# Kernel optimization log

Measured on AMD Instinct MI355X. Metric: run time of the kernel, lower is better.

## Reference

```python
import math
import jax
import jax.numpy as jnp
from jax import lax
import numpy as np

D_MODEL = 1024
BATCH = 2
SEQ = 16384
DEPTH = 4

HEAD_DIM = 64
SB_HEADS = 4
GLA_HEADS = 4
GLA_KEY_DIM = 32
GLA_VAL_DIM = 64
GLA_LOW_RANK = 16
GLA_GATE_NORM = 16.0
GLA_CHUNK = 16
DN_HEADS = 4
DN_CONV = 4
DN_CHUNK = 64
DIL_HEADS = 4
DIL_PATTERNS = ((128, 1), (512, 4), (2048, 16))
DIL_BLOCK = 128
SB_BLOCK = 128
N_BRANCH = 4
BRANCH_WIDTH = 4 * HEAD_DIM
ROPE_THETA = 500000.0
ROT_DIM = HEAD_DIM // 4
D_FF = 4 * D_MODEL
EPS = 1e-6

IN_SIZES = (
    SB_HEADS * HEAD_DIM, SB_HEADS * HEAD_DIM, SB_HEADS * HEAD_DIM,
    GLA_HEADS * GLA_KEY_DIM, GLA_HEADS * GLA_KEY_DIM, GLA_HEADS * GLA_VAL_DIM, GLA_LOW_RANK, GLA_HEADS * GLA_VAL_DIM,
    3 * DN_HEADS * HEAD_DIM, DN_HEADS, DN_HEADS, DN_HEADS * HEAD_DIM,
    DIL_HEADS * HEAD_DIM, DIL_HEADS * HEAD_DIM, DIL_HEADS * HEAD_DIM,
    N_BRANCH * D_MODEL,
)
N_IN = sum(IN_SIZES)
IN_OFFSETS = tuple(int(o) for o in np.cumsum(IN_SIZES)[:-1])


def rms_norm(x, g):
    xf = x.astype(jnp.float32)
    y = xf * lax.rsqrt(jnp.mean(xf * xf, axis=-1, keepdims=True) + EPS)
    return (y * g.astype(jnp.float32)).astype(x.dtype)


def l2norm(x):
    xf = x.astype(jnp.float32)
    return xf * lax.rsqrt(jnp.sum(xf * xf, axis=-1, keepdims=True) + EPS)


def rope_partial(x, pos):
    half = ROT_DIM // 2
    inv_freq = ROPE_THETA ** (-jnp.arange(half, dtype=jnp.float32) / half)
    ang = pos.astype(jnp.float32)[:, None] * inv_freq[None, :]
    cos = jnp.cos(ang)[None, :, None, :]
    sin = jnp.sin(ang)[None, :, None, :]
    x1 = x[..., :half].astype(jnp.float32)
    x2 = x[..., half:ROT_DIM].astype(jnp.float32)
    rot = jnp.concatenate([x1 * cos - x2 * sin, x2 * cos + x1 * sin], axis=-1).astype(x.dtype)
    return jnp.concatenate([rot, x[..., ROT_DIM:]], axis=-1)


def _chunk(t, c):
    B, S = t.shape[:2]
    t = t.reshape(B, S // c, c, *t.shape[2:]).astype(jnp.float32)
    return jnp.moveaxis(t, [1, 3], [0, 2])


def _unchunk(t):
    nc, B, H, c, d = t.shape
    return jnp.moveaxis(t, [0, 2], [1, 3]).reshape(B, nc * c, H, d)


def causal_conv(x, w):
    K = w.shape[-1]
    rhs = w.T[:, None, :].astype(x.dtype)
    return lax.conv_general_dilated(x, rhs, window_strides=(1,), padding=[(K - 1, 0)],
                                    dimension_numbers=('NWC', 'WIO', 'NWC'), feature_group_count=x.shape[-1])


def stick_breaking_attention(q, k, v):
    B, S, H, dh = q.shape
    nb = S // SB_BLOCK
    scale = dh ** -0.5

    def blocks(t):
        return t.reshape(B, nb, SB_BLOCK, H, dh).transpose(1, 0, 3, 2, 4)

    qb, kb, vb = blocks(q), blocks(k), blocks(v)
    pq_np, pk_np = np.tril_indices(nb)
    pq = jnp.asarray(pq_np, dtype=jnp.int32)
    pk = jnp.asarray(pk_np, dtype=jnp.int32)
    r_idx = jnp.arange(SB_BLOCK, dtype=jnp.int32)
    later = (r_idx[:, None] > r_idx[None, :]).astype(jnp.float32)

    def pair(args):
        i, j = args
        z = jnp.einsum('bhqc,bhkc->bhqk', qb[i], kb[j]).astype(jnp.float32) * scale
        causal = (j * SB_BLOCK + r_idx)[None, :] < (i * SB_BLOCK + r_idx)[:, None]
        z = jnp.where(causal, z, -jnp.inf)
        sp = jax.nn.softplus(z)
        between = -jnp.einsum('bhqk,kc->bhqc', sp, later)
        w = jnp.exp(z - sp + between)
        o = jnp.einsum('bhqk,bhkc->bhqc', w, vb[j].astype(jnp.float32))
        return o, -jnp.sum(sp, axis=-1)

    o_all, r_all = lax.map(pair, (pq, pk))
    R = jnp.zeros((nb, nb, B, H, SB_BLOCK), jnp.float32).at[pq, pk].set(r_all)
    later_blocks = lax.cumsum(R, axis=1, reverse=True) - R
    factor = jnp.exp(later_blocks[pq, pk])
    out = jax.ops.segment_sum(factor[..., None] * o_all, pq, num_segments=nb)
    return out.transpose(1, 0, 3, 2, 4).reshape(B, S, H, dh).astype(v.dtype)


def gla_chunked(q, k, v, log_a):
    B, S, H, dk = q.shape
    dv = v.shape[-1]
    c = GLA_CHUNK
    qc, kc, vc = _chunk(q, c), _chunk(k, c), _chunk(v, c)
    b = jnp.cumsum(_chunk(log_a, c), axis=-2)
    causal = jnp.tril(jnp.ones((c, c), dtype=bool))
    decay = jnp.exp(jnp.where(causal[:, :, None], b[..., :, None, :] - b[..., None, :, :], -jnp.inf))
    scores = jnp.einsum('nbhic,nbhjc,nbhijc->nbhij', qc, kc, decay)
    o_intra = jnp.einsum('nbhij,nbhjd->nbhid', scores, vc)
    q_in = qc * jnp.exp(b)
    k_up = kc * jnp.exp(b[..., -1:, :] - b)
    a_last = jnp.exp(b[..., -1, :])

    def step(state, inp):
        q_i, k_i, v_i, a_i = inp
        o_i = jnp.einsum('bhic,bhcd->bhid', q_i, state)
        state = a_i[..., None] * state + jnp.einsum('bhic,bhid->bhcd', k_i, v_i)
        return state, o_i

    _, o_inter = lax.scan(step, jnp.zeros((B, H, dk, dv), jnp.float32), (q_in, k_up, vc, a_last))
    return _unchunk(o_intra + o_inter).astype(v.dtype)


def gla_branch(q, k, v, lr, r, w_lr2, b_lr, norm_g):
    B, S, H, dk = q.shape
    log_a = jax.nn.log_sigmoid((lr @ w_lr2 + b_lr).astype(jnp.float32)) / GLA_GATE_NORM
    o = gla_chunked(q * dk ** -0.5, k, v, log_a.reshape(B, S, H, dk))
    return rms_norm(o, norm_g) * jax.nn.silu(r)


def gated_delta_chunked(q, k, v, g, beta):
    B, S, H, dk = q.shape
    dv = v.shape[-1]
    c = DN_CHUNK
    qc, kc, vc = _chunk(q, c), _chunk(k, c), _chunk(v, c)
    bc = _chunk(beta, c)
    G = jnp.cumsum(_chunk(g, c), axis=-1)
    incl = jnp.tril(jnp.ones((c, c), dtype=bool))
    strict = jnp.tril(jnp.ones((c, c), dtype=bool), -1)
    decay = jnp.exp(jnp.where(incl, G[..., :, None] - G[..., None, :], -jnp.inf))
    kb = kc * bc[..., None]
    lower = jnp.where(strict, jnp.einsum('nbhic,nbhjc->nbhij', kb, kc) * decay, 0.0)
    rhs = jnp.concatenate([vc * bc[..., None], kb * jnp.exp(G)[..., None]], axis=-1)
    sol = lax.linalg.triangular_solve(jnp.eye(c, dtype=jnp.float32) + lower, rhs,
                                      left_side=True, lower=True, unit_diagonal=True)
    u, w = sol[..., :dv], sol[..., dv:]
    scores = jnp.where(incl, jnp.einsum('nbhic,nbhjc->nbhij', qc, kc) * decay, 0.0)
    q_in = qc * jnp.exp(G)[..., None]
    k_up = kc * jnp.exp(G[..., -1:] - G)[..., None]
    a_last = jnp.exp(G[..., -1])

    def step(state, inp):
        q_i, k_i, u_i, w_i, s_i, a_i = inp
        v_new = u_i - jnp.einsum('bhic,bhcd->bhid', w_i, state)
        o_i = jnp.einsum('bhic,bhcd->bhid', q_i, state) + jnp.einsum('bhij,bhjd->bhid', s_i, v_new)
        state = a_i[..., None, None] * state + jnp.einsum('bhic,bhid->bhcd', k_i, v_new)
        return state, o_i

    _, o = lax.scan(step, jnp.zeros((B, H, dk, dv), jnp.float32), (q_in, k_up, u, w, scores, a_last))
    return _unchunk(o).astype(v.dtype)


def deltanet_branch(qkv, a, b, gate, conv_w, a_log, dt_bias, norm_g):
    B, S, _ = qkv.shape
    qkv = jax.nn.silu(causal_conv(qkv, conv_w))
    q, k, v = [t.reshape(B, S, DN_HEADS, HEAD_DIM) for t in jnp.split(qkv, 3, axis=-1)]
    q = l2norm(q) * HEAD_DIM ** -0.5
    k = l2norm(k)
    beta = jax.nn.sigmoid(b.astype(jnp.float32))
    g = -jnp.exp(a_log.astype(jnp.float32)) * jax.nn.softplus(a.astype(jnp.float32) + dt_bias.astype(jnp.float32))
    o = gated_delta_chunked(q, k, v, g, beta)
    return rms_norm(o, norm_g) * jax.nn.silu(gate)


def dilated_pattern(q, k, v, dil, n_keys):
    B, S, H, dh = q.shape
    L = S // dil
    nb = -(-L // DIL_BLOCK)
    Lp = nb * DIL_BLOCK

    def strided(t):
        t = t.reshape(B, L, dil, H, dh).transpose(0, 2, 3, 1, 4)
        t = jnp.pad(t, ((0, 0), (0, 0), (0, 0), (0, Lp - L), (0, 0)))
        return t.reshape(B, dil, H, nb, DIL_BLOCK, dh)

    def with_prev(t):
        prev = jnp.pad(t[:, :, :, :-1], ((0, 0), (0, 0), (0, 0), (1, 0), (0, 0), (0, 0)))
        return jnp.concatenate([prev, t], axis=-2)

    qs = strided(q)
    kk = with_prev(strided(k))
    vv = with_prev(strided(v)).astype(jnp.float32)
    s = jnp.einsum('brhnqc,brhnkc->brhnqk', qs, kk).astype(jnp.float32) * HEAD_DIM ** -0.5
    qi = jnp.arange(DIL_BLOCK)[:, None]
    kj = jnp.arange(2 * DIL_BLOCK)[None, :]
    m = qi + DIL_BLOCK - kj
    key_n = jnp.arange(nb)[:, None, None] * DIL_BLOCK - DIL_BLOCK + kj[None]
    valid = (m >= 0) & (m <= n_keys) & (key_n >= 0)
    s = jnp.where(valid, s, -jnp.inf)
    mx = jnp.max(s, axis=-1)
    p = jnp.exp(s - mx[..., None])
    den = jnp.sum(p, axis=-1)
    num = jnp.einsum('brhnqk,brhnkc->brhnqc', p, vv)

    def unstrided(t):
        t = t.reshape(B, dil, H, Lp, *t.shape[5:])[:, :, :, :L]
        t = jnp.moveaxis(t, 3, 1)
        return t.reshape(B, S, H, *t.shape[4:])

    return unstrided(mx), unstrided(den), unstrided(num)


def dilated_branch(q, k, v, q_g, k_g):
    S = q.shape[1]
    pos = jnp.arange(S, dtype=jnp.int32)
    q = rope_partial(rms_norm(q, q_g), pos)
    k = rope_partial(rms_norm(k, k_g), pos)
    stats = [dilated_pattern(q, k, v, dil, window // dil) for window, dil in DIL_PATTERNS]
    mx = jnp.stack([st[0] for st in stats])
    den = jnp.stack([st[1] for st in stats])
    num = jnp.stack([st[2] for st in stats])
    w = jnp.exp(mx - jnp.max(mx, axis=0, keepdims=True))
    out = jnp.sum(w[..., None] * num, axis=0) / jnp.sum(w * den, axis=0)[..., None]
    return out.astype(v.dtype)


def hybrid_layer(x, g_mix, g_mlp, w_in, gla_w_lr2, gla_b_lr, gla_norm_g, dn_conv_w, dn_a_log, dn_dt_bias,
                 dn_norm_g, dil_q_g, dil_k_g, w_branch, w_out, w_mlp_in, w_mlp_out):
    B, S, _ = x.shape
    h = rms_norm(x, g_mix)
    (sb_q, sb_k, sb_v, gla_q, gla_k, gla_v, gla_lr, gla_r, dn_qkv, dn_a, dn_b, dn_gate,
     dil_q, dil_k, dil_v, gate_logits) = jnp.split(h @ w_in, IN_OFFSETS, axis=-1)

    def heads(t, n):
        return t.reshape(B, S, n, -1)

    o_sb = stick_breaking_attention(heads(sb_q, SB_HEADS), heads(sb_k, SB_HEADS), heads(sb_v, SB_HEADS))
    o_gla = gla_branch(heads(gla_q, GLA_HEADS), heads(gla_k, GLA_HEADS), heads(gla_v, GLA_HEADS), gla_lr,
                       heads(gla_r, GLA_HEADS), gla_w_lr2, gla_b_lr, gla_norm_g)
    o_dn = deltanet_branch(dn_qkv, dn_a, dn_b, heads(dn_gate, DN_HEADS), dn_conv_w, dn_a_log, dn_dt_bias, dn_norm_g)
# ... rest of the reference not shown
```

## Files before the change

### kernel.hip

```cpp
#include <hip/hip_runtime.h>
#include <hip/hip_cooperative_groups.h>
#include <cstdio>
namespace cg = cooperative_groups;

#define LAS __attribute__((address_space(3)))
typedef unsigned short bf16_t;
typedef short bf16x8 __attribute__((ext_vector_type(8)));
typedef short bf16x4 __attribute__((ext_vector_type(4)));
typedef float f32x4 __attribute__((ext_vector_type(4)));
typedef unsigned u32x4 __attribute__((ext_vector_type(4)));
typedef unsigned u32x2 __attribute__((ext_vector_type(2)));

constexpr int T_TOK = 32768, SEQ = 16384, DM = 1024, NP = 3584, DFF = 4096;
constexpr int C_SBQ = 0, C_SBK = 256, C_SBV = 512, C_GQ = 768, C_GK = 896, C_GV = 1024, C_GLR = 1280, C_GR = 1296, C_DQKV = 1552, C_DA = 2320, C_DB = 2324,
              C_DG = 2328, C_LQ = 2584, C_LK = 2840, C_LV = 3096, C_GATE = 3352, N_IN = 7448;
constexpr int O_SB = 0, O_GLA = 256, O_DN = 512, O_DIL = 768;
constexpr float EPS = 1e-6f;
constexpr int NLAYER = 4, NPH = 11;
constexpr size_t SZ_WIN = (size_t)NP * DM * 2, SZ_WG = (size_t)4096 * DM * 2, SZ_WB = (size_t)4096 * 256 * 2, SZ_WO = (size_t)DM * DM * 2, SZ_W1 = (size_t)DFF * DM * 2, SZ_W2 = (size_t)DM * DFF * 2;
constexpr size_t OFF_WIN = 0, OFF_WG = OFF_WIN + SZ_WIN, OFF_WB = OFF_WG + SZ_WG, OFF_WO = OFF_WB + SZ_WB, OFF_W1 = OFF_WO + SZ_WO, OFF_W2 = OFF_W1 + SZ_W1;
constexpr size_t OFF_B = OFF_W2 + SZ_W2;
constexpr size_t SZ_B = (size_t)T_TOK * 4096 * 2;
constexpr size_t OFF_GLAU = OFF_B + (size_t)T_TOK * NP * 2;
constexpr size_t OFF_GLAA = OFF_GLAU + (size_t)2048 * 2048 * 4;
// ... 70 lines not shown
                            for (int j = 0; j < 4; ++j) { float a = fmaxf(v0[j], 0.f), b = fmaxf(v1[j], 0.f); v0[j] = a * a; v1[j] = b * b; } }
                        u32x4 o; o.x = pk2(v0[0], v0[1]); o.y = pk2(v0[2], v0[3]); o.z = pk2(v1[0], v1[1]); o.w = pk2(v1[2], v1[3]);
                        *(u32x4*)(rowp + bj * HALF) = o; } }
        } else if (mode == 2) {
            const int col0 = u.pn * BM + wc * 32 + 4 * fq;
#pragma unroll
            for (int ai = 0; ai < 2; ++ai) { f32x4 xi[4][2][2];
#pragma unroll
                for (int m = 0; m < 4; ++m) { const size_t ro = (size_t)(row0 + ai * HALF + m * 16) * DM + col0;
#pragma unroll
                    for (int bj = 0; bj < 2; ++bj)
#pragma unroll
                        for (int n = 0; n < 2; ++n) xi[m][bj][n] = *(const f32x4*)(Xin + ro + bj * HALF + n * 16); }
                __builtin_amdgcn_sched_barrier(0);
#pragma unroll
                for (int m = 0; m < 4; ++m) { const size_t ro = (size_t)(row0 + ai * HALF + m * 16) * DM + col0;
#pragma unroll
                    for (int bj = 0; bj < 2; ++bj)
#pragma unroll
                        for (int n = 0; n < 2; ++n) *(f32x4*)(Xout + ro + bj * HALF + n * 16) = xi[m][bj][n] + acc[ai][bj][m][n]; }
                __builtin_amdgcn_sched_barrier(0); }
        } else {
            const int ch0 = u.pn * 64 + wc * 16 + 4 * fq;
#pragma unroll
            for (int ai = 0; ai < 2; ++ai) { u32x2 y[4][2][2];
#pragma unroll
                for (int m = 0; m < 4; ++m) { const size_t row = (size_t)(row0 + ai * HALF + m * 16);
#pragma unroll
                    for (int bj = 0; bj < 2; ++bj)
#pragma unroll
                        for (int n = 0; n < 2; ++n) y[m][bj][n] = *(const u32x2*)(Y + row * 4096 + (2 * bj + n) * 1024 + ch0); }
                __builtin_amdgcn_sched_barrier(0);
#pragma unroll
                for (int m = 0; m < 4; ++m) { const size_t row = (size_t)(row0 + ai * HALF + m * 16); f32x4 s = {0.f, 0.f, 0.f, 0.f};
#pragma unroll
                    for (int bj = 0; bj < 2; ++bj)
#pragma unroll
                        for (int n = 0; n < 2; ++n) { const u32x2 yy = y[m][bj][n]; const f32x4 a = acc[ai][bj][m][n];
                            s[0] += sigmoid_fast(a[0]) * bflo(yy.x); s[1] += sigmoid_fast(a[1]) * bfhi(yy.x); s[2] += sigmoid_fast(a[2]) * bflo(yy.y); s[3] += sigmoid_fast(a[3]) * bfhi(yy.y); }
                    u32x2 o; o.x = pk2(s[0], s[1]); o.y = pk2(s[2], s[3]); *(u32x2*)(O + row * DM + ch0) = o; }
                __builtin_amdgcn_sched_barrier(0); }
        }
    }
};

__device__ __forceinline__ void gemm_phase(LAS unsigned char* lds, const Gemm g, const StaticOrder& S, const Epi& E) {
    const int tid = TIDX, wid = __builtin_amdgcn_readfirstlane(tid >> 6), lane = tid & 63, wr = wid >> 2, wc = wid & 3, fr = lane & 15, fq = lane >> 4;
    const int K = g.K, nt = K / BK, lda = g.lda;
    unsigned voffA[2], voffB[2];
#pragma unroll
    for (int i = 0; i < 2; ++i) { int R, C; stage_rc(tid * 16 + i * 8192, R, C); const int Rb = (E.mode < 2) ? ((R & ~31) + perm32(R & 31)) : R;
        voffA[i] = (unsigned)(R * lda + C) * 2u; voffB[i] = (unsigned)(Rb * K + C) * 2u; }
    const size_t kstep = (size_t)(BK * 2);
    const size_t hstepA = (size_t)HALF * lda * 2, hstepB = (size_t)HALF * K * 2;
    const size_t tstepA = 2 * hstepA, tstepB = 2 * hstepB;
    const unsigned ldsw = (unsigned)wid * 1024u;
    const int aoff = lds_byte(wr * 64 + fr, fq * 8), boff = lds_byte(wc * 32 + fr, fq * 8);
#define PG8_SA(b, h) (((b) * 2 + (h)) * HTB)
#define PG8_SB(b, h) ((4 + (b) * 2 + (h)) * HTB)
#define PG8_STAGE(bufoff, gbase, voff) do { _Pragma("unroll") for (int _i = 0; _i < 2; ++_i) \
        __builtin_amdgcn_global_load_lds((const unsigned*)((const char*)(gbase) + (voff)[_i]), (LAS unsigned*)(lds + (bufoff) + ldsw + _i * 8192), 16, 0, 0); } while (0)
#define PG8_LDA(dst, b, h) do { _Pragma("unroll") for (int m = 0; m < 4; ++m) _Pragma("unroll") for (int k = 0; k < 2; ++k) dst[m][k] = *(const LAS bf16x8*)(lds + PG8_SA(b, h) + aoff + m * 2048 + k * 1024); } while (0)
#define PG8_LDB(dst, b, h) do { _Pragma("unroll") for (int n = 0; n < 2; ++n) _Pragma("unroll") for (int k = 0; k < 2; ++k) dst[n][k] = *(const LAS bf16x8*)(lds + PG8_SB(b, h) + boff + n * 2048 + k * 1024); } while (0)
#define PG8_MMA(ai, bj, At, Bt) do { __builtin_amdgcn_s_setprio(1); _Pragma("unroll") for (int m = 0; m < 4; ++m) _Pragma("unroll") for (int n = 0; n < 2; ++n) _Pragma("unroll") for (int k = 0; k < 2; ++k) \
        acc[ai][bj][m][n] = __builtin_amdgcn_mfma_f32_16x16x32_bf16(Bt[n][k], At[m][k], acc[ai][bj][m][n], 0, 0, 0); __builtin_amdgcn_s_setprio(0); } while (0)
#define PG8_WAIT_V(n) asm volatile("s_waitcnt vmcnt(" #n ")" ::: "memory")
#define PG8_WAIT_L(n) asm volatile("s_waitcnt lgkmcnt(" #n ")" ::: "memory")
#define PG8_BAR __builtin_amdgcn_s_barrier()
#define PG8_SCHED __builtin_amdgcn_sched_barrier(0)
#define PG8_APTR(u) ((const char*)g.A + (size_t)(u).pm * tstepA + (size_t)(((u).pn >> g.a_sh) * g.a_mul) * 2)
    Unit cur, nxt; int ui = 0;
    if (!S.next(0, cur)) return;
    f32x4 acc[2][2][4][2];
#pragma unroll
    for (int a = 0; a < 2; ++a)
#pragma unroll
        for (int b = 0; b < 2; ++b)
#pragma unroll
            for (int m = 0; m < 4; ++m)
#pragma unroll
                for (int n = 0; n < 2; ++n) acc[a][b][m][n] = (f32x4){0.f, 0.f, 0.f, 0.f};
    bf16x8 At[4][2], B0[2][2], B1[2][2];
    const char* cA = PG8_APTR(cur); const char* cB = (const char*)g.Bt + (size_t)cur.pn * tstepB;
    PG8_STAGE(PG8_SB(0, 0), cB, voffB); PG8_STAGE(PG8_SA(0, 0), cA, voffA); PG8_STAGE(PG8_SB(0, 1), cB + hstepB, voffB); PG8_STAGE(PG8_SA(0, 1), cA + hstepA, voffA);
    if (wr == 1) PG8_BAR;
    PG8_WAIT_V(4); PG8_BAR;
    PG8_STAGE(PG8_SB(1, 0), cB + kstep, voffB); PG8_STAGE(PG8_SA(1, 0), cA + kstep, voffA); PG8_STAGE(PG8_SB(1, 1), cB + hstepB + kstep, voffB);
    PG8_WAIT_V(6); PG8_BAR;
    for (;;) {
        const bool has_next = S.next(ui + 1, nxt);
        const char* nA = has_next ? PG8_APTR(nxt) : cA; const char* nB = has_next ? (const char*)g.Bt + (size_t)nxt.pn * tstepB : cB;
        for (int t = 0; t < nt; t += 2) {
            const bool last = (t == nt - 2);
            const char* a1 = cA + (size_t)(t + 1) * kstep;
            const char* a2 = last ? nA : cA + (size_t)(t + 2) * kstep; const char* b2 = last ? nB : cB + (size_t)(t + 2) * kstep;
            const char* a3 = a2 + kstep; const char* b3 = b2 + kstep;
            PG8_LDB(B0, 0, 0); PG8_SCHED; PG8_LDA(At, 0, 0); PG8_STAGE(PG8_SA(1, 1), a1 + hstepA, voffA);
            PG8_WAIT_L(8); PG8_BAR; PG8_WAIT_L(0); PG8_MMA(0, 0, At, B0); PG8_BAR; PG8_SCHED;
            PG8_LDB(B1, 0, 1); PG8_STAGE(PG8_SB(0, 0), b2, voffB);
            PG8_BAR; PG8_WAIT_L(0); PG8_MMA(0, 1, At, B1); PG8_BAR;
            PG8_LDA(At, 0, 1); PG8_STAGE(PG8_SA(0, 0), a2, voffA);
            PG8_BAR; PG8_WAIT_L(0); PG8_MMA(1, 0, At, B0); PG8_BAR; PG8_SCHED;
            PG8_STAGE(PG8_SB(0, 1), b2 + hstepB, voffB);
            PG8_WAIT_V(6); PG8_BAR; PG8_MMA(1, 1, At, B1); PG8_BAR;
            PG8_LDB(B0, 1, 0); PG8_SCHED; PG8_LDA(At, 1, 0); PG8_STAGE(PG8_SA(0, 1), a2 + hstepA, voffA);
            PG8_WAIT_L(8); PG8_BAR; PG8_WAIT_L(0); PG8_MMA(0, 0, At, B0); PG8_BAR; PG8_SCHED;
            PG8_LDB(B1, 1, 1); PG8_STAGE(PG8_SB(1, 0), b3, voffB);
            PG8_BAR; PG8_WAIT_L(0); PG8_MMA(0, 1, At, B1); PG8_BAR;
            PG8_LDA(At, 1, 1); PG8_STAGE(PG8_SA(1, 0), a3, voffA);
            PG8_BAR; PG8_WAIT_L(0); PG8_MMA(1, 0, At, B0); PG8_BAR; PG8_SCHED;
            PG8_STAGE(PG8_SB(1, 1), b3 + hstepB, voffB);
            PG8_WAIT_V(6); PG8_BAR; PG8_MMA(1, 1, At, B1); PG8_BAR;
        }
        E(acc, cur, wr, wc, fr, fq);
        if (!has_next) break;
#pragma unroll
        for (int a = 0; a < 2; ++a)
#pragma unroll
            for (int b = 0; b < 2; ++b)
#pragma unroll
                for (int m = 0; m < 4; ++m)
#pragma unroll
                    for (int n = 0; n < 2; ++n) acc[a][b][m][n] = (f32x4){0.f, 0.f, 0.f, 0.f};
        cur = nxt; cA = nA; cB = nB; ++ui;
    }
    PG8_WAIT_V(0);
    if (wr == 0) PG8_BAR;
    PG8_BAR;
#undef PG8_SA
#undef PG8_SB
#undef PG8_STAGE
#undef PG8_LDA
#undef PG8_LDB
#undef PG8_MMA
#undef PG8_WAIT_V
#undef PG8_WAIT_L
#undef PG8_BAR
#undef PG8_SCHED
#undef PG8_APTR
}
}

__device__ __forceinline__ void run_gemm(LAS unsigned char* lds, const bf16_t* A, int lda, int a_sh, int a_mul, const bf16_t* Bt, int N, int K, const pg8::Epi& E) {
    pg8::Gemm g; g.A = A; g.Bt = Bt; g.M = T_TOK; g.N = N; g.K = K; g.lda = lda; g.a_sh = a_sh; g.a_mul = a_mul;
    pg8::StaticOrder S; S.init(T_TOK, N, (int)gridDim.x, (int)blockIdx.x);
    pg8::gemm_phase(lds, g, S, E);
}

__device__ __forceinline__ void rmsnorm_phase(const float* X, const float* g, bf16_t* H) {
    const int lane = TIDX & 63, gw = blockIdx.x * 8 + (TIDX >> 6), NW = gridDim.x * 8;
    f32x4 gv[4];
#pragma unroll
    for (int j = 0; j < 4; ++j) gv[j] = *(const f32x4*)(g + 4 * (lane + 64 * j));
    for (int row = gw; row < T_TOK; row += 4 * NW) {
        f32x4 v[4][4];
#pragma unroll
        for (int q = 0; q < 4; ++q) { const int rr = row + q * NW; if (rr < T_TOK) {
#pragma unroll
            for (int j = 0; j < 4; ++j) v[q][j] = *(const f32x4*)(X + (size_t)rr * DM + 4 * (lane + 64 * j)); } }
#pragma unroll
        for (int q = 0; q < 4; ++q) { const int rr = row + q * NW; if (rr < T_TOK) { float s = 0.f;
#pragma unroll
            for (int j = 0; j < 4; ++j) s += v[q][j][0] * v[q][j][0] + v[q][j][1] * v[q][j][1] + v[q][j][2] * v[q][j][2] + v[q][j][3] * v[q][j][3];
            const float rstd = rsqrtf(wave_sum(s) * (1.f / DM) + EPS);
#pragma unroll
            for (int j = 0; j < 4; ++j) { u32x2 o; o.x = pk2(v[q][j][0] * rstd * gv[j][0], v[q][j][1] * rstd * gv[j][1]); o.y = pk2(v[q][j][2] * rstd * gv[j][2], v[q][j][3] * rstd * gv[j][3]);
                *(u32x2*)(H + (size_t)rr * DM + 4 * (lane + 64 * j)) = o; } } }
    }
}
__device__ __forceinline__ int wmap(int mat, int j) {
    if (mat == 0) return j < C_GATE ? j : -1;
    if (mat == 1) { const int pn = j >> 8, rho = j & 255, bj = rho >> 7, wc = (rho >> 5) & 3, n = (rho >> 4) & 1, fq = (rho >> 2) & 3, jj = rho & 3;
        return C_GATE + (2 * bj + n) * 1024 + 64 * pn + 16 * wc + 4 * fq + jj; }
    return j;
}
struct WItem { const float* src; bf16_t* dst; int ld, K, mat, k0, n0; };
__device__ __forceinline__ WItem wdecode(const Params& p, int l, int r) {
    constexpr int I0 = 16 * 56, I1 = 16 * 64, I2 = 4 * 4 * 16, I3 = 16 * 16, I4 = 16 * 64;
    WItem w;
    if (r < I0) { w.src = p.w_in + (size_t)l * DM * N_IN; w.ld = N_IN; w.K = DM; w.dst = (bf16_t*)(p.ws + OFF_WIN); w.mat = 0; w.k0 = (r / 56) * 64; w.n0 = (r % 56) * 64; return w; } r -= I0;
    if (r < I1) { w.src = p.w_in + (size_t)l * DM * N_IN; w.ld = N_IN; w.K = DM; w.dst = (bf16_t*)(p.ws + OFF_WG); w.mat = 1; w.k0 = (r / 64) * 64; w.n0 = (r % 64) * 64; return w; } r -= I1;
    if (r < I2) { const int nb = r / 64, q = r % 64; w.src = p.w_branch + ((size_t)l * 4 + nb) * 256 * DM; w.ld = DM; w.K = 256; w.dst = (bf16_t*)(p.ws + OFF_WB) + (size_t)nb * 1024 * 256; w.mat = 2; w.k0 = (q / 16) * 64; w.n0 = (q % 16) * 64; return w; } r -= I2;
    if (r < I3) { w.src = p.w_out + (size_t)l * DM * DM; w.ld = DM; w.K = DM; w.dst = (bf16_t*)(p.ws + OFF_WO); w.mat = 2; w.k0 = (r / 16) * 64; w.n0 = (r % 16) * 64; return w; } r -= I3;
    if (r < I4) { w.src = p.w_mlp_in + (size_t)l * DM * DFF; w.ld = DFF; w.K = DM; w.dst = (bf16_t*)(p.ws + OFF_W1); w.mat = 2; w.k0 = (r / 64) * 64; w.n0 = (r % 64) * 64; return w; } r -= I4;
    w.src = p.w_mlp_out + (size_t)l * DFF * DM; w.ld = DM; w.K = DFF; w.dst = (bf16_t*)(p.ws + OFF_W2); w.mat = 2; w.k0 = (r / 16) * 64; w.n0 = (r % 16) * 64; return w;
}
__device__ __forceinline__ void wload(const WItem& w, int tid, float (&v)[8]) {
    const int nn = tid & 63; const int c = wmap(w.mat, w.n0 + nn);
#pragma unroll
    for (int i = 0; i < 8; ++i) { const int kk = i * 8 + (tid >> 6); v[i] = (c >= 0) ? w.src[(size_t)(w.k0 + kk) * w.ld + c] : 0.f; }
}
__device__ __forceinline__ void wconv_phase(const Params& p, int l, LAS unsigned char* lds) {
    LAS float* scr = (LAS float*)lds;
    constexpr int NI = 16 * 56 + 16 * 64 + 4 * 4 * 16 + 16 * 16 + 16 * 64 + 64 * 16;
    const int tid = TIDX, G = gridDim.x;
    int it = blockIdx.x;
    if (it >= NI) return;
    WItem w0 = wdecode(p, l, it), w1 = w0, w2 = w0; float v0[8], v1[8], v2[8];
    wload(w0, tid, v0);
    if (it + G < NI) { w1 = wdecode(p, l, it + G); wload(w1, tid, v1); }
    for (; it < NI; it += G) {
        if (it + 2 * G < NI) { w2 = wdecode(p, l, it + 2 * G); wload(w2, tid, v2); }
        { const int nn = tid & 63;
#pragma unroll
          for (int i = 0; i < 8; ++i) scr[(i * 8 + (tid >> 6)) * 65 + nn] = v0[i]; }
        __syncthreads();
        { const int kk2 = (tid & 31) * 2;
#pragma unroll
          for (int i = 0; i < 4; ++i) { const int nn = i * 16 + (tid >> 5); *(unsigned*)(w0.dst + (size_t)(w0.n0 + nn) * w0.K + w0.k0 + kk2) = pk2(scr[kk2 * 65 + nn], scr[(kk2 + 1) * 65 + nn]); } }
        __syncthreads();
// ... 22 lines not shown
            K_[g][ks] = *(const bf16x8*)(base + (size_t)((jj) * 128 + g * 16 + ll) * NP + C_SBK + h * 64 + ks * 32 + qd * 8); \
        const bf16_t* vp_ = base + (size_t)((jj) * 128 + 2 * (tid >> 3)) * NP + C_SBV + h * 64 + (tid & 7) * 8; A_ = *(const bf16x8*)vp_; C_ = *(const bf16x8*)(vp_ + NP); } while (0)
    SB_LOAD(qi, kc, va, vc);
    for (int j = qi; j >= 0; --j) {
        bf16x8 kn[8][2], van, vcn;
        { const int jn = j > 0 ? j - 1 : 0; SB_LOAD(jn, kn, van, vcn); }
        {
#pragma unroll
            for (int e = 0; e < 8; ++e) *(LAS unsigned*)(vt + ((tid & 7) * 8 + e) * VTS + 2 * (tid >> 3)) = (unsigned)(unsigned short)va[e] | ((unsigned)(unsigned short)vc[e] << 16);
        }
        f32x4 s[8];
#pragma unroll
        for (int g = 0; g < 8; ++g) { s[g] = (f32x4){0.f, 0.f, 0.f, 0.f};
#pragma unroll
            for (int ks = 0; ks < 2; ++ks) s[g] = MFMA16(kc[g][ks], qf[ks], s[g]); }
        const bool diag = (j == qi);
        f32x4 sp[8], lb[8]; float Gt[8], abq[8];
#pragma unroll
        for (int g = 0; g < 8; ++g) {
#pragma unroll
            for (int r = 0; r < 4; ++r) { const float z = s[g][r] * 0.125f; float spv = softplusf_(z), lbv = z - spv;
                if (diag && !(16 * g + 4 * qd + r < wave * 16 + ll)) { spv = 0.f; lbv = -INFINITY; }
                sp[g][r] = spv; lb[g][r] = lbv; }
            const float L = (sp[g][0] + sp[g][1]) + (sp[g][2] + sp[g][3]);
            const float L0 = __shfl(L, ll), L1 = __shfl(L, ll + 16), L2 = __shfl(L, ll + 32), L3 = __shfl(L, ll + 48);
            Gt[g] = (L0 + L1) + (L2 + L3);
            abq[g] = (qd < 1 ? L1 : 0.f) + (qd < 2 ? L2 : 0.f) + (qd < 3 ? L3 : 0.f);
        }
        float run = 0.f; bf16x8 pf[4]; f32x4 w[8];
#pragma unroll
        for (int g = 7; g >= 0; --g) {
            const float bs = carry - run - abq[g];
            w[g][3] = __expf(lb[g][3] + bs);
            w[g][2] = __expf(lb[g][2] + bs - sp[g][3]);
            w[g][1] = __expf(lb[g][1] + bs - (sp[g][3] + sp[g][2]));
            w[g][0] = __expf(lb[g][0] + bs - (sp[g][3] + sp[g][2] + sp[g][1]));
            run += Gt[g];
        }
#pragma unroll
        for (int g2 = 0; g2 < 4; ++g2) pf[g2] = pk8(w[2 * g2], w[2 * g2 + 1]);
        carry -= run;
        __syncthreads();
        {
            bf16x8 af[4][4];
#pragma unroll
            for (int c = 0; c < 4; ++c)
#pragma unroll
                for (int g2 = 0; g2 < 4; ++g2) { const LAS bf16_t* vr = vt + (16 * c + ll) * VTS + 32 * g2 + 4 * qd; af[c][g2] = mk8(*(const LAS u32x2*)vr, *(const LAS u32x2*)(vr + 16)); }
            __builtin_amdgcn_sched_barrier(0);
#pragma unroll
            for (int c = 0; c < 4; ++c)
#pragma unroll
                for (int g2 = 0; g2 < 4; ++g2) oacc[c] = MFMA16(af[c][g2], pf[g2], oacc[c]);
        }
        const int done = __all(carry < -104.f) ? 1 : 0;
        if (lane == 0) flag[wave] = done;
        __syncthreads();
        int all = 1;
#pragma unroll
        for (int i = 0; i < 8; ++i) all &= flag[i];
        if (__builtin_amdgcn_readfirstlane(all)) break;
        __syncthreads();
#pragma unroll
        for (int g = 0; g < 8; ++g) { kc[g][0] = kn[g][0]; kc[g][1] = kn[g][1]; }
        va = van; vc = vcn;
    }
#undef SB_LOAD
    bf16_t* op = (bf16_t*)(p.ws + OFF_O) + (size_t)(b * SEQ + q0 + wave * 16 + ll) * DM + O_SB + h * 64 + 4 * qd;
#pragma unroll
    for (int c = 0; c < 4; ++c) { u32x2 o; o.x = pk2(oacc[c][0], oacc[c][1]); o.y = pk2(oacc[c][2], oacc[c][3]); *(u32x2*)(op + 16 * c) = o; }
    __syncthreads();
}

__device__ __forceinline__ void dil_task(const Params& p, int l, LAS unsigned char* lds, int pat, int task) {
    constexpr int RS = 72, VTS = 268;
    const int tid = TIDX, wave = tid >> 6, lane = tid & 63, ll = lane & 15, qd = lane >> 4;
    const int dil = pat == 0 ? 1 : (pat == 1 ? 4 : 16), nb = (SEQ / dil) / 128;
    const int n = task % nb, r = (task / nb) % dil, bh = task / (nb * dil), b = bh >> 2, h = bh & 3;
    const bf16_t* base = (const bf16_t*)(p.ws + OFF_B) + (size_t)b * SEQ * NP;
    LAS bf16_t* qs = (LAS bf16_t*)lds;
    LAS bf16_t* ks = qs + 128 * RS;
    LAS bf16_t* vt = ks + 256 * RS;
    LAS float* gq = (LAS float*)(vt + 64 * VTS);
    const bool isq = tid < 128; const int ridx = isq ? n * 128 + tid : n * 128 - 128 + (tid - 128), rpos = ridx * dil + r;
    u32x4 raw[8];
    if (tid < 384 && ridx >= 0) { const bf16_t* src = base + (size_t)rpos * NP + (isq ? C_LQ : C_LK) + h * 64;
#pragma unroll
        for (int c8 = 0; c8 < 8; ++c8) raw[c8] = *(const u32x4*)(src + c8 * 8); }
    if (tid < 128) gq[tid] = tid < 64 ? p.dil_q_g[l * 64 + tid] : p.dil_k_g[l * 64 + tid - 64];
    bf16x8 vreg[2][2];
#pragma unroll
    for (int ps = 0; ps < 2; ++ps) { const int kj = 2 * (ps * 64 + (tid >> 3)), idx = n * 128 - 128 + kj;
        vreg[ps][0] = (bf16x8){0, 0, 0, 0, 0, 0, 0, 0}; vreg[ps][1] = (bf16x8){0, 0, 0, 0, 0, 0, 0, 0};
        if (idx >= 0) { const bf16_t* vp = base + (size_t)(idx * dil + r) * NP + C_LV + h * 64 + (tid & 7) * 8; vreg[ps][0] = *(const bf16x8*)vp; vreg[ps][1] = *(const bf16x8*)(vp + (size_t)dil * NP); } }
    __syncthreads();
    if (tid < 384) {
        const int idx = ridx;
        LAS bf16_t* dst = isq ? qs + tid * RS : ks + (tid - 128) * RS;
        if (idx >= 0) {
            const int pos = rpos;
            float xv[64]; float ss = 0.f;
#pragma unroll
            for (int c8 = 0; c8 < 8; ++c8) { const u32x4 u = raw[c8];
                xv[c8 * 8 + 0] = bflo(u.x); xv[c8 * 8 + 1] = bfhi(u.x); xv[c8 * 8 + 2] = bflo(u.y); xv[c8 * 8 + 3] = bfhi(u.y);
                xv[c8 * 8 + 4] = bflo(u.z); xv[c8 * 8 + 5] = bfhi(u.z); xv[c8 * 8 + 6] = bflo(u.w); xv[c8 * 8 + 7] = bfhi(u.w); }
#pragma unroll
            for (int c = 0; c < 64; ++c) ss += xv[c] * xv[c];
            const float rstd = rsqrtf(ss * (1.f / 64.f) + EPS);
            const LAS float* gg = gq + (isq ? 0 : 64);
#pragma unroll
            for (int c = 0; c < 64; ++c) xv[c] = xv[c] * rstd * gg[c];
#pragma unroll
            for (int i = 0; i < 8; ++i) {
                const float invf = exp2f(-(float)i * (18.931568569324174f / 8.f));
                const float ang = (float)pos * invf;
                double rev = (double)ang * 0.15915494309189535; rev -= rint(rev);
                const float a2 = (float)(rev * 6.283185307179586);
                const float cs = __cosf(a2), sn = __sinf(a2);
                const float x1 = xv[i], x2 = xv[i + 8]; xv[i] = x1 * cs - x2 * sn; xv[i + 8] = x2 * cs + x1 * sn;
            }
#pragma unroll
            for (int c8 = 0; c8 < 8; ++c8) { u32x4 o; o.x = pk2(xv[c8 * 8], xv[c8 * 8 + 1]); o.y = pk2(xv[c8 * 8 + 2], xv[c8 * 8 + 3]); o.z = pk2(xv[c8 * 8 + 4], xv[c8 * 8 + 5]); o.w = pk2(xv[c8 * 8 + 6], xv[c8 * 8 + 7]);
                *(LAS u32x4*)(dst + c8 * 8) = o; }
        } else {
#pragma unroll
            for (int c8 = 0; c8 < 8; ++c8) *(LAS u32x4*)(dst + c8 * 8) = (u32x4){0u, 0u, 0u, 0u};
        }
    }
    {
#pragma unroll
        for (int ps = 0; ps < 2; ++ps) { const int kj = 2 * (ps * 64 + (tid >> 3));
#pragma unroll
            for (int e = 0; e < 8; ++e) *(LAS unsigned*)(vt + ((tid & 7) * 8 + e) * VTS + kj) = (unsigned)(unsigned short)vreg[ps][0][e] | ((unsigned)(unsigned short)vreg[ps][1][e] << 16); }
    }
    __syncthreads();
    const size_t tok = (size_t)b * SEQ + (size_t)(n * 128 + 16 * wave + ll) * dil + r;
    bf16_t* op = (bf16_t*)(p.ws + OFF_O) + tok * DM + O_DIL + h * 64 + 4 * qd;
    float* st = (float*)(p.ws + OFF_DSTAT) + (tok * 4 + h) * 2;
    u32x2 pv[4]; float mo = 0.f, dd = 0.f;
    if (pat > 0) { mo = st[0]; dd = st[1];
#pragma unroll
        for (int c = 0; c < 4; ++c) pv[c] = *(const u32x2*)(op + 16 * c); }
    bf16x8 qf[2];
#pragma unroll
    for (int k2 = 0; k2 < 2; ++k2) qf[k2] = *(const LAS bf16x8*)(qs + (16 * wave + ll) * RS + k2 * 32 + qd * 8);
    f32x4 s[10]; float mx = -INFINITY;
    {   bf16x8 kf[10][2];
#pragma unroll
        for (int gi = 0; gi < 10; ++gi) { const int g = wave + gi, gc = g < 16 ? g : 15;
#pragma unroll
            for (int k2 = 0; k2 < 2; ++k2) kf[gi][k2] = *(const LAS bf16x8*)(ks + (16 * gc + ll) * RS + k2 * 32 + qd * 8); }
        __builtin_amdgcn_sched_barrier(0);
#pragma unroll
        for (int gi = 0; gi < 10; ++gi) { s[gi] = (f32x4){0.f, 0.f, 0.f, 0.f};
#pragma unroll
            for (int k2 = 0; k2 < 2; ++k2) s[gi] = MFMA16(kf[gi][k2], qf[k2], s[gi]); }
    }
#pragma unroll
    for (int gi = 0; gi < 10; ++gi) {
        const int g = wave + gi;
#pragma unroll
        for (int rr = 0; rr < 4; ++rr) { const int kj = 16 * g + 4 * qd + rr, m = (16 * wave + ll) + 128 - kj;
            const bool valid = (g < 16) && (m >= 0) && (m <= 128) && (n * 128 - 128 + kj >= 0);
            const float v = valid ? s[gi][rr] * 0.125f : -INFINITY; s[gi][rr] = v; mx = fmaxf(mx, v); }
    }
    mx = fmaxf(mx, __shfl_xor(mx, 16)); mx = fmaxf(mx, __shfl_xor(mx, 32));
    float den = 0.f; bf16x8 pf[5];
#pragma unroll
    for (int gi = 0; gi < 10; ++gi)
#pragma unroll
        for (int rr = 0; rr < 4; ++rr) { const float e = __expf(s[gi][rr] - mx); s[gi][rr] = e; den += e; }
    den += __shfl_xor(den, 16); den += __shfl_xor(den, 32);
#pragma unroll
    for (int g2 = 0; g2 < 5; ++g2) pf[g2] = pk8(s[2 * g2], s[2 * g2 + 1]);
    f32x4 oacc[4];
    {   bf16x8 af[4][5];
#pragma unroll
        for (int c = 0; c < 4; ++c)
#pragma unroll
            for (int g2 = 0; g2 < 5; ++g2) {
                const int ga = wave + 2 * g2, gb = ga + 1, gac = ga < 16 ? ga : 15, gbc = gb < 16 ? gb : 15;
                const LAS bf16_t* vr = vt + (16 * c + ll) * VTS + 4 * qd;
                af[c][g2] = mk8(*(const LAS u32x2*)(vr + 16 * gac), *(const LAS u32x2*)(vr + 16 * gbc)); }
        __builtin_amdgcn_sched_barrier(0);
#pragma unroll
        for (int c = 0; c < 4; ++c) { oacc[c] = (f32x4){0.f, 0.f, 0.f, 0.f};
// ... 269 lines not shown
#define DN_COMMIT(st) do { LAS unsigned char* sb_ = lds + (st) * STG; _Pragma("unroll") for (int m_ = 0; m_ < 4; ++m_) *(LAS u32x4*)(sb_ + m_ * MATB + lrow * (RS * 2) + lc8 * 16) = pre[st][m_]; \
        if (tid < 128) *(LAS u32x4*)(sb_ + 4 * MATB + lrow * (RS * 2) + lc8 * 16) = pre[st][4]; } while (0)
    DN_ISSUE(0, 0); DN_ISSUE(1, 1); DN_COMMIT(0); DN_COMMIT(1); DN_ISSUE(2, 2); DN_ISSUE(3, 0); DN_ISSUE(4, 1);
    f32x4 S[4];
#pragma unroll
    for (int m = 0; m < 4; ++m) S[m] = (f32x4){0.f, 0.f, 0.f, 0.f};
    __syncthreads();
#define DN_FRAG(mat, mt, k2) ({ const LAS bf16_t* _r = (const LAS bf16_t*)(sb + (mat) * MATB) + (16 * (mt) + ll) * RS + 32 * (k2) + 4 * qd; mk8(*(const LAS u32x2*)_r, *(const LAS u32x2*)(_r + 16)); })
#define DN_STEP(n, st) do { \
        DN_COMMIT(((st) + 2) % 3); \
        DN_ISSUE((n) + 5, ((st) + 2) % 3); \
        if (wave < 1) { \
            const LAS unsigned char* sb = lds + (st) * STG; \
              \
            u32x2 uc[4]; bf16x8 fw[4][2], fk[4][2], fq[4][2], fs[4][2]; \
            _Pragma("unroll") for (int m = 0; m < 4; ++m) _Pragma("unroll") for (int k2 = 0; k2 < 2; ++k2) fw[m][k2] = DN_FRAG(0, m, k2); \
            _Pragma("unroll") for (int m = 0; m < 4; ++m) uc[m] = *(const LAS u32x2*)((const LAS bf16_t*)(sb + 4 * MATB) + ll * RS + 16 * m + 4 * qd); \
            _Pragma("unroll") for (int m = 0; m < 4; ++m) _Pragma("unroll") for (int k2 = 0; k2 < 2; ++k2) fk[m][k2] = DN_FRAG(1, m, k2); \
            const float a = alL[n]; \
            __builtin_amdgcn_sched_barrier(0); \
            bf16x8 Sb[2], Vb[2]; \
            Sb[0] = pk8(S[0], S[1]); Sb[1] = pk8(S[2], S[3]); \
            f32x4 vn[4], oo[4]; \
            _Pragma("unroll") for (int m = 0; m < 4; ++m) { f32x4 acc = {0.f, 0.f, 0.f, 0.f}; \
                _Pragma("unroll") for (int k2 = 0; k2 < 2; ++k2) acc = MFMA16(fw[m][k2], Sb[k2], acc); \
                vn[m][0] = bflo(uc[m].x) - acc[0]; vn[m][1] = bfhi(uc[m].x) - acc[1]; vn[m][2] = bflo(uc[m].y) - acc[2]; vn[m][3] = bfhi(uc[m].y) - acc[3]; } \
            Vb[0] = pk8(vn[0], vn[1]); Vb[1] = pk8(vn[2], vn[3]); \
            _Pragma("unroll") for (int m = 0; m < 4; ++m) _Pragma("unroll") for (int k2 = 0; k2 < 2; ++k2) { fq[m][k2] = DN_FRAG(2, m, k2); fs[m][k2] = DN_FRAG(3, m, k2); } \
            __builtin_amdgcn_sched_barrier(0); \
            _Pragma("unroll") for (int m = 0; m < 4; ++m) { f32x4 acc = S[m] * a; \
                _Pragma("unroll") for (int k2 = 0; k2 < 2; ++k2) acc = MFMA16(fk[m][k2], Vb[k2], acc); \
                S[m] = acc; } \
            _Pragma("unroll") for (int m = 0; m < 4; ++m) { f32x4 acc = {0.f, 0.f, 0.f, 0.f};   \
                _Pragma("unroll") for (int k2 = 0; k2 < 2; ++k2) { acc = MFMA16(Sb[k2], fq[m][k2], acc); acc = MFMA16(Vb[k2], fs[m][k2], acc); } \
                oo[m] = acc; } \
            bf16_t* op = (bf16_t*)(p.ws + OFF_O) + ((size_t)b * SEQ + (n) * 64 + ll) * DM + O_DN + h * 64 + d0 + 4 * qd; \
            _Pragma("unroll") for (int m = 0; m < 4; ++m) { u32x2 o; o.x = pk2(oo[m][0], oo[m][1]); o.y = pk2(oo[m][2], oo[m][3]); *(u32x2*)(op + (size_t)(16 * m) * DM) = o; } \
        } \
        __syncthreads(); \
    } while (0)
    for (int n = 0; n < 255; n += 3) { DN_STEP(n, 0); DN_STEP(n + 1, 1); DN_STEP(n + 2, 2); }
    DN_STEP(255, 0);
#undef DN_STEP
#undef DN_FRAG
#undef DN_ISSUE
#undef DN_COMMIT
}
__device__ __forceinline__ void dn_norm_task(const Params& p, int l, int task8) {
    const int tid = TIDX, d8 = (tid & 7) * 8;
    u32x4 uu[8], gg[8];
#pragma unroll
    for (int sub = 0; sub < 8; ++sub) { const int pair = (task8 * 8 + sub) * 64 + (tid >> 3), tok = pair >> 2, h = pair & 3;
        uu[sub] = *(const u32x4*)((const bf16_t*)(p.ws + OFF_O) + (size_t)tok * DM + O_DN + h * 64 + d8);
        gg[sub] = *(const u32x4*)((const bf16_t*)(p.ws + OFF_B) + (size_t)tok * NP + C_DG + h * 64 + d8); }
    float gn[8];
#pragma unroll
    for (int e = 0; e < 8; ++e) gn[e] = p.dn_norm_g[l * 64 + d8 + e];
#pragma unroll
    for (int sub = 0; sub < 8; ++sub) { const int pair = (task8 * 8 + sub) * 64 + (tid >> 3), tok = pair >> 2, h = pair & 3;
        const u32x4 u = uu[sub], gt = gg[sub];
        const float ov[8] = {bflo(u.x), bfhi(u.x), bflo(u.y), bfhi(u.y), bflo(u.z), bfhi(u.z), bflo(u.w), bfhi(u.w)};
        const float gv[8] = {bflo(gt.x), bfhi(gt.x), bflo(gt.y), bfhi(gt.y), bflo(gt.z), bfhi(gt.z), bflo(gt.w), bfhi(gt.w)};
        float ss = 0.f;
#pragma unroll
        for (int e = 0; e < 8; ++e) ss += ov[e] * ov[e];
        ss += __shfl_xor(ss, 1); ss += __shfl_xor(ss, 2); ss += __shfl_xor(ss, 4);
        const float rstd = rsqrtf(ss * (1.f / 64.f) + EPS);
        float r[8];
#pragma unroll
        for (int e = 0; e < 8; ++e) r[e] = ov[e] * rstd * gn[e] * gv[e] * sigmoidf_(gv[e]);
        u32x4 o; o.x = pk2(r[0], r[1]); o.y = pk2(r[2], r[3]); o.z = pk2(r[4], r[5]); o.w = pk2(r[6], r[7]);
        *(u32x4*)((bf16_t*)(p.ws + OFF_O) + (size_t)tok * DM + O_DN + h * 64 + d8) = o; }
}

__device__ __forceinline__ int next_task(int* cnt, LAS int* slot, int& pre) {
    __syncthreads();
    if (TIDX == 0) *slot = pre;
    __syncthreads();
    const int t = __builtin_amdgcn_readfirstlane(*slot);
    if (TIDX == 0) pre = atomicAdd(cnt, 1);
    return t;
}
__device__ __forceinline__ void mix_phase(const Params& p, int l, int k, LAS unsigned char* lds) {
    const int xcc = (int)((unsigned)__builtin_amdgcn_s_getreg((3 << 11) | 20) & 7u);
    int* cnt = (int*)((unsigned*)(p.ws + OFF_BAR) + 3456  ) + ((l * 3 + k) * 8 + xcc) * 4;
#define XQ_MAP(i_) ((((i_) >> 2) * 8 + xcc) * 4 + ((i_) & 3))
    LAS int* slot = (LAS int*)(lds + LDS_BYTES + 16);
    int pre = 0; if (TIDX == 0) pre = atomicAdd(cnt, 1);
    unsigned* gready = (unsigned*)(p.ws + OFF_CNT) + 32 + l * 8;
    if (k == 0) {
        for (;;) { int t = next_task(cnt, slot, pre); t = XQ_MAP(t);
            if (t < 2048) { dn_prep_task(p, l, lds, t); continue; } t -= 2048;
            if (t < 1024) { dil_task(p, l, lds, 0, t); continue; } t -= 1024;
            if (t < 2048) { gla_a_task(p, l, lds, t); continue; }
            break; }
    } else if (k == 1) {
        for (;;) { int t = next_task(cnt, slot, pre); t = XQ_MAP(t);
            if (t < 32) { dn_scan_task(p, l, lds, t); continue; } t -= 32;
            if (t < 32) { gla_scan_task(p, lds, t, gready + (t >> 2)); continue; } t -= 32;
            if (t < 1024) { sb_task(p, l, lds, t); continue; } t -= 1024;
            if (t < 1024) { dil_task(p, l, lds, 1, t); continue; } t -= 1024;
            if (t < 2048) { gla_c_task(p, l, lds, t, gready); continue; }
            break; }
    } else {
        for (;;) { int t = next_task(cnt, slot, pre); t = XQ_MAP(t);
            if (t < 1024) { dil_task(p, l, lds, 2, t); continue; } t -= 1024;
            if (t < 256) { dn_norm_task(p, l, t); continue; }
            break; }
    }
}
#undef XQ_MAP

#define XB_TMO      128
#define XB_XCNT(j)  (256  + 64 * (j))
#define XB_XSUB(j)  (1280 + 64 * (j))
#define XB_XGEN(j)  (2304 + 64 * (j))
#define XB_TOP      3328
#define XB_TOPGEN   3392
#define XCD_BAR_WORDS 3456
#define XB_SPIN_CAP (1u << 22)
__device__ __forceinline__ unsigned xb_ld(unsigned* p)              { return __hip_atomic_load(p, __ATOMIC_RELAXED, __HIP_MEMORY_SCOPE_AGENT); }
__device__ __forceinline__ unsigned xb_add(unsigned* p, unsigned v) { return __hip_atomic_fetch_add(p, v, __ATOMIC_RELAXED, __HIP_MEMORY_SCOPE_AGENT); }
__device__ __forceinline__ unsigned xb_xcc_id() { return (unsigned)__builtin_amdgcn_s_getreg((3 << 11) | 20) & 0xFu; }
#define XB_SPIN(cond, bar) do { unsigned _sp = 0; while (cond) { __builtin_amdgcn_s_sleep(1); \
    if ((++_sp & 255u) == 0u) { if (xb_ld(&(bar)[XB_TMO])) break; if (_sp > XB_SPIN_CAP) { atomicAdd(&(bar)[XB_TMO], 1u); break; } } } } while (0)
struct XcdBarrier { unsigned* bar; unsigned x; volatile LAS unsigned* st; };
__device__ __forceinline__ XcdBarrier xcd_barrier_post(unsigned* bar, volatile LAS unsigned* st) {
    XcdBarrier b; b.bar = bar; b.x = xb_xcc_id(); b.st = st;
    if (TIDX == 0) (void)xb_add(&bar[XB_XCNT(b.x)], 1u);
    return b;
}
__device__ __forceinline__ void xcd_barrier_complete(unsigned* bar, unsigned x, unsigned& nloc, unsigned& nx) {
    const unsigned G = gridDim.x * gridDim.y * gridDim.z;
    unsigned sum, cnt, mine, sp = 0u;
    for (;;) {
        sum = 0u; cnt = 0u; mine = 0u;
#pragma unroll
        for (unsigned j = 0; j < 16; ++j) { const unsigned c = xb_ld(&bar[XB_XCNT(j)]); sum += c; cnt += (c > 0u) ? 1u : 0u; mine = (j == x) ? c : mine; }
        if (sum == G) break;
        __builtin_amdgcn_s_sleep(1);
        if ((++sp & 255u) == 0u) { if (xb_ld(&bar[XB_TMO])) break; if (sp > XB_SPIN_CAP) { atomicAdd(&bar[XB_TMO], 1u); break; } }
    }
    nloc = mine > 0u ? mine : 1u; nx = cnt > 0u ? cnt : 1u;
}
__device__ __forceinline__ void xcd_barrier(const XcdBarrier& b) {
    asm volatile("s_waitcnt vmcnt(0)" ::: "memory");
    __syncthreads();
    if (TIDX == 0) {
        unsigned* bar = b.bar;
        __builtin_amdgcn_s_waitcnt(0);
        unsigned nloc = b.st[0], nx = b.st[1];
        if (nloc == 0u) { xcd_barrier_complete(bar, b.x, nloc, nx); b.st[0] = nloc; b.st[1] = nx; }
        const unsigned old = xb_add(&bar[XB_XSUB(b.x)], 1u);
        const unsigned gen = old / nloc;
        if (old + 1u == (gen + 1u) * nloc) {
            __builtin_amdgcn_fence(__ATOMIC_RELEASE, "agent");
            asm volatile("s_waitcnt vmcnt(0)" ::: "memory");
            const unsigned og = xb_add(&bar[XB_TOP], 1u);
            const unsigned tg = og / nx;
            if (og + 1u == (tg + 1u) * nx) xb_add(&bar[XB_TOPGEN], 1u);
            else XB_SPIN(xb_ld(&bar[XB_TOPGEN]) == tg, bar);
            __builtin_amdgcn_fence(__ATOMIC_ACQUIRE, "agent");
            xb_add(&bar[XB_XGEN(b.x)], 1u);
            asm volatile("s_waitcnt vmcnt(0)" ::: "memory");
        } else {
            XB_SPIN(xb_ld(&bar[XB_XGEN(b.x)]) == gen, bar);
            __builtin_amdgcn_fence(__ATOMIC_ACQUIRE, "agent");
            asm volatile("s_waitcnt vmcnt(0)" ::: "memory");
        }
    }
    __syncthreads();
}

__global__ void __launch_bounds__(512) fwd_kernel(Params p) {
    extern __shared__ __attribute__((aligned(16))) unsigned char shm[];
    LAS unsigned char* lds = (LAS unsigned char*)shm;
    cg::grid_group grid = cg::this_grid();
    unsigned char* ws = p.ws;
    volatile LAS unsigned* bst = (volatile LAS unsigned*)(lds + LDS_BYTES);
    if (TIDX < 2) bst[TIDX] = 0u;
    __syncthreads();
    XcdBarrier gbar; gbar.bar = (unsigned*)(ws + OFF_BAR); gbar.x = 0; gbar.st = bst;
    if (p.ph_hi - p.ph_lo > 1) gbar = xcd_barrier_post((unsigned*)(ws + OFF_BAR), bst);
    if (p.ph_hi > 1000000) grid.sync();
    for (int ph = p.ph_lo; ph < p.ph_hi; ++ph) {
        const int l = ph / NPH, k = ph % NPH;
        const float* xin = (l == 0) ? p.x : p.out;
        if (k == 0) {
            wconv_phase(p, l, lds);
            rmsnorm_phase(xin, p.g_mix + l * DM, (bf16_t*)(ws + OFF_H));
        } else if (k == 8) {
            rmsnorm_phase(p.out, p.g_mlp + l * DM, (bf16_t*)(ws + OFF_H));
        } else if (k >= 2 && k <= 4) {
            mix_phase(p, l, k - 2, lds);
// ... 44 lines not shown
```

Baseline: 8.138 ms.

## Coarsen GEMM pipeline phases, drop dil register prefetch and per-XCD task queues

The GEMM inner loop merges pairs of MFMA phases so each barrier pair covers two MMAs with combined LDS fragment loads and staging, which halves the barrier count. The wave-row barrier skew now happens around each tile's epilogue instead of only at kernel end. The dilated-attention task stops prefetching Q/K rows into registers before the V load and reads them inside the normalization loop instead. The per-XCD task counters with XCD-interleaved index mapping are replaced by one global atomic counter per phase. Together these cut barriers and register pressure, at the cost of less latency hiding and more contention and worse locality on the shared counter.

Measured after the change: 7.921 ms. 2.7% less time.

```diff
diff --git a/kernel.hip b/kernel.hip
--- a/kernel.hip
+++ b/kernel.hip
@@ -176,9 +176,9 @@
                 for (int n = 0; n < 2; ++n) acc[a][b][m][n] = (f32x4){0.f, 0.f, 0.f, 0.f};
     bf16x8 At[4][2], B0[2][2], B1[2][2];
     const char* cA = PG8_APTR(cur); const char* cB = (const char*)g.Bt + (size_t)cur.pn * tstepB;
-    PG8_STAGE(PG8_SB(0, 0), cB, voffB); PG8_STAGE(PG8_SA(0, 0), cA, voffA); PG8_STAGE(PG8_SB(0, 1), cB + hstepB, voffB); PG8_STAGE(PG8_SA(0, 1), cA + hstepA, voffA);
+    PG8_STAGE(PG8_SB(0, 0), cB, voffB); PG8_STAGE(PG8_SB(0, 1), cB + hstepB, voffB); PG8_STAGE(PG8_SA(0, 0), cA, voffA); PG8_STAGE(PG8_SA(0, 1), cA + hstepA, voffA);
     if (wr == 1) PG8_BAR;
-    PG8_WAIT_V(4); PG8_BAR;
+    PG8_WAIT_V(2); PG8_BAR;
     PG8_STAGE(PG8_SB(1, 0), cB + kstep, voffB); PG8_STAGE(PG8_SA(1, 0), cA + kstep, voffA); PG8_STAGE(PG8_SB(1, 1), cB + hstepB + kstep, voffB);
     PG8_WAIT_V(6); PG8_BAR;
     for (;;) {
@@ -189,23 +189,16 @@
             const char* a1 = cA + (size_t)(t + 1) * kstep;
             const char* a2 = last ? nA : cA + (size_t)(t + 2) * kstep; const char* b2 = last ? nB : cB + (size_t)(t + 2) * kstep;
             const char* a3 = a2 + kstep; const char* b3 = b2 + kstep;
-            PG8_LDB(B0, 0, 0); PG8_SCHED; PG8_LDA(At, 0, 0); PG8_STAGE(PG8_SA(1, 1), a1 + hstepA, voffA);
-            PG8_WAIT_L(8); PG8_BAR; PG8_WAIT_L(0); PG8_MMA(0, 0, At, B0); PG8_BAR; PG8_SCHED;
-            PG8_LDB(B1, 0, 1); PG8_STAGE(PG8_SB(0, 0), b2, voffB);
-            PG8_BAR; PG8_WAIT_L(0); PG8_MMA(0, 1, At, B1); PG8_BAR;
-            PG8_LDA(At, 0, 1); PG8_STAGE(PG8_SA(0, 0), a2, voffA);
-            PG8_BAR; PG8_WAIT_L(0); PG8_MMA(1, 0, At, B0); PG8_BAR; PG8_SCHED;
-            PG8_STAGE(PG8_SB(0, 1), b2 + hstepB, voffB);
-            PG8_WAIT_V(6); PG8_BAR; PG8_MMA(1, 1, At, B1); PG8_BAR;
-            PG8_LDB(B0, 1, 0); PG8_SCHED; PG8_LDA(At, 1, 0); PG8_STAGE(PG8_SA(0, 1), a2 + hstepA, voffA);
-            PG8_WAIT_L(8); PG8_BAR; PG8_WAIT_L(0); PG8_MMA(0, 0, At, B0); PG8_BAR; PG8_SCHED;
-            PG8_LDB(B1, 1, 1); PG8_STAGE(PG8_SB(1, 0), b3, voffB);
-            PG8_BAR; PG8_WAIT_L(0); PG8_MMA(0, 1, At, B1); PG8_BAR;
-            PG8_LDA(At, 1, 1); PG8_STAGE(PG8_SA(1, 0), a3, voffA);
-            PG8_BAR; PG8_WAIT_L(0); PG8_MMA(1, 0, At, B0); PG8_BAR; PG8_SCHED;
-            PG8_STAGE(PG8_SB(1, 1), b3 + hstepB, voffB);
-            PG8_WAIT_V(6); PG8_BAR; PG8_MMA(1, 1, At, B1); PG8_BAR;
+            PG8_LDB(B0, 0, 0); PG8_LDB(B1, 0, 1); PG8_SCHED; PG8_LDA(At, 0, 0); PG8_STAGE(PG8_SA(1, 1), a1 + hstepA, voffA);
+            PG8_WAIT_V(8); PG8_WAIT_L(0); PG8_BAR; PG8_MMA(0, 0, At, B0); PG8_MMA(0, 1, At, B1); PG8_BAR; PG8_SCHED;
+            PG8_LDA(At, 0, 1); PG8_STAGE(PG8_SB(0, 0), b2, voffB); PG8_STAGE(PG8_SB(0, 1), b2 + hstepB, voffB); PG8_STAGE(PG8_SA(0, 0), a2, voffA);
+            PG8_WAIT_V(8); PG8_WAIT_L(0); PG8_BAR; PG8_MMA(1, 0, At, B0); PG8_MMA(1, 1, At, B1); PG8_BAR; PG8_SCHED;
+            PG8_LDB(B0, 1, 0); PG8_LDB(B1, 1, 1); PG8_SCHED; PG8_LDA(At, 1, 0); PG8_STAGE(PG8_SA(0, 1), a2 + hstepA, voffA);
+            PG8_WAIT_V(8); PG8_WAIT_L(0); PG8_BAR; PG8_MMA(0, 0, At, B0); PG8_MMA(0, 1, At, B1); PG8_BAR; PG8_SCHED;
+            PG8_LDA(At, 1, 1); PG8_STAGE(PG8_SB(1, 0), b3, voffB); PG8_STAGE(PG8_SB(1, 1), b3 + hstepB, voffB); PG8_STAGE(PG8_SA(1, 0), a3, voffA);
+            PG8_WAIT_V(8); PG8_WAIT_L(0); PG8_BAR; PG8_MMA(1, 0, At, B0); PG8_MMA(1, 1, At, B1); PG8_BAR; PG8_SCHED;
         }
+        if (wr == 0) PG8_BAR;
         E(acc, cur, wr, wc, fr, fq);
         if (!has_next) break;
 #pragma unroll
@@ -217,9 +210,9 @@
 #pragma unroll
                     for (int n = 0; n < 2; ++n) acc[a][b][m][n] = (f32x4){0.f, 0.f, 0.f, 0.f};
         cur = nxt; cA = nA; cB = nB; ++ui;
+        if (wr == 1) PG8_BAR;
     }
     PG8_WAIT_V(0);
-    if (wr == 0) PG8_BAR;
     PG8_BAR;
 #undef PG8_SA
 #undef PG8_SB
@@ -408,11 +401,6 @@
     LAS bf16_t* ks = qs + 128 * RS;
     LAS bf16_t* vt = ks + 256 * RS;
     LAS float* gq = (LAS float*)(vt + 64 * VTS);
-    const bool isq = tid < 128; const int ridx = isq ? n * 128 + tid : n * 128 - 128 + (tid - 128), rpos = ridx * dil + r;
-    u32x4 raw[8];
-    if (tid < 384 && ridx >= 0) { const bf16_t* src = base + (size_t)rpos * NP + (isq ? C_LQ : C_LK) + h * 64;
-#pragma unroll
-        for (int c8 = 0; c8 < 8; ++c8) raw[c8] = *(const u32x4*)(src + c8 * 8); }
     if (tid < 128) gq[tid] = tid < 64 ? p.dil_q_g[l * 64 + tid] : p.dil_k_g[l * 64 + tid - 64];
     bf16x8 vreg[2][2];
 #pragma unroll
@@ -421,13 +409,14 @@
         if (idx >= 0) { const bf16_t* vp = base + (size_t)(idx * dil + r) * NP + C_LV + h * 64 + (tid & 7) * 8; vreg[ps][0] = *(const bf16x8*)vp; vreg[ps][1] = *(const bf16x8*)(vp + (size_t)dil * NP); } }
     __syncthreads();
     if (tid < 384) {
-        const int idx = ridx;
+        const bool isq = tid < 128; const int idx = isq ? n * 128 + tid : n * 128 - 128 + (tid - 128);
         LAS bf16_t* dst = isq ? qs + tid * RS : ks + (tid - 128) * RS;
         if (idx >= 0) {
-            const int pos = rpos;
+            const int pos = idx * dil + r;
+            const bf16_t* src = base + (size_t)pos * NP + (isq ? C_LQ : C_LK) + h * 64;
             float xv[64]; float ss = 0.f;
 #pragma unroll
-            for (int c8 = 0; c8 < 8; ++c8) { const u32x4 u = raw[c8];
+            for (int c8 = 0; c8 < 8; ++c8) { const u32x4 u = *(const u32x4*)(src + c8 * 8);
                 xv[c8 * 8 + 0] = bflo(u.x); xv[c8 * 8 + 1] = bfhi(u.x); xv[c8 * 8 + 2] = bflo(u.y); xv[c8 * 8 + 3] = bfhi(u.y);
                 xv[c8 * 8 + 4] = bflo(u.z); xv[c8 * 8 + 5] = bfhi(u.z); xv[c8 * 8 + 6] = bflo(u.w); xv[c8 * 8 + 7] = bfhi(u.w); }
 #pragma unroll
@@ -863,20 +852,18 @@
     return t;
 }
 __device__ __forceinline__ void mix_phase(const Params& p, int l, int k, LAS unsigned char* lds) {
-    const int xcc = (int)((unsigned)__builtin_amdgcn_s_getreg((3 << 11) | 20) & 7u);
-    int* cnt = (int*)((unsigned*)(p.ws + OFF_BAR) + 3456  ) + ((l * 3 + k) * 8 + xcc) * 4;
-#define XQ_MAP(i_) ((((i_) >> 2) * 8 + xcc) * 4 + ((i_) & 3))
+    int* cnt = (int*)(p.ws + OFF_CNT) + l * 3 + k;
     LAS int* slot = (LAS int*)(lds + LDS_BYTES + 16);
     int pre = 0; if (TIDX == 0) pre = atomicAdd(cnt, 1);
     unsigned* gready = (unsigned*)(p.ws + OFF_CNT) + 32 + l * 8;
     if (k == 0) {
-        for (;;) { int t = next_task(cnt, slot, pre); t = XQ_MAP(t);
+        for (;;) { int t = next_task(cnt, slot, pre);
             if (t < 2048) { dn_prep_task(p, l, lds, t); continue; } t -= 2048;
             if (t < 1024) { dil_task(p, l, lds, 0, t); continue; } t -= 1024;
             if (t < 2048) { gla_a_task(p, l, lds, t); continue; }
             break; }
     } else if (k == 1) {
-        for (;;) { int t = next_task(cnt, slot, pre); t = XQ_MAP(t);
+        for (;;) { int t = next_task(cnt, slot, pre);
             if (t < 32) { dn_scan_task(p, l, lds, t); continue; } t -= 32;
             if (t < 32) { gla_scan_task(p, lds, t, gready + (t >> 2)); continue; } t -= 32;
             if (t < 1024) { sb_task(p, l, lds, t); continue; } t -= 1024;
@@ -884,13 +871,12 @@
             if (t < 2048) { gla_c_task(p, l, lds, t, gready); continue; }
             break; }
     } else {
-        for (;;) { int t = next_task(cnt, slot, pre); t = XQ_MAP(t);
+        for (;;) { int t = next_task(cnt, slot, pre);
             if (t < 1024) { dil_task(p, l, lds, 2, t); continue; } t -= 1024;
             if (t < 256) { dn_norm_task(p, l, t); continue; }
             break; }
     }
 }
-#undef XQ_MAP
 
 #define XB_TMO      128
 #define XB_XCNT(j)  (256  + 64 * (j))
```
